# Performance work log

Measured on AMD Instinct MI355X. Metric: run time of the kernel, lower is better.

## Reference

```python
"""One inference step (prompt group + sample group) of a 2-layer hybrid decoder trunk.

Each layer uses Hymba-style parallel head groups. A single combined input projection
w_in (D_MODEL -> PROJ_WIDTH) is partitioned column-wise as
[q | f | i | g | B | C | h]. The first four blocks (each HGRN_WIDTH wide) feed mixer A,
an HGRN2 gated linear recurrence with state expansion: 4 heads of head_dim 128, state
128x128 per head, with a layer-wise growing forget-gate lower bound. The last three
blocks (each CONV_WIDTH wide) feed mixer B, a short gated convolution
y = B * conv3(C * h) with a depthwise causal width-3 convolution. The two group outputs
are concatenated and passed through a single output projection w_out. A dense
squared-ReLU MLP follows. Both sublayers use DeepNorm post-normalisation:
x <- LayerNorm(alpha * x + sublayer(x)).

Inputs:
  x_prompt   (BATCH, SEQ, D_MODEL)             new sequences, positions 0..SEQ-1
  x_sample   (DEC_BATCH, DEC_SEQ, D_MODEL)     new tokens at positions PAST_LEN..PAST_LEN+DEC_SEQ-1
  state_hgrn (DEPTH, DEC_BATCH, HGRN_HEADS, HGRN_HEAD_DIM, HGRN_HEAD_DIM)  HGRN2 matrix states
  state_conv (DEPTH, DEC_BATCH, CONV_K-1, CONV_WIDTH)  last CONV_K-1 conv input rows (C*h)
  weights (stacked over DEPTH).
Returns the tuple:
  (y_prompt          (BATCH, SEQ, D_MODEL),
   y_sample          (DEC_BATCH, DEC_SEQ, D_MODEL),
   new_hgrn_prompt   (DEPTH, BATCH, HGRN_HEADS, HGRN_HEAD_DIM, HGRN_HEAD_DIM),
   new_conv_prompt   (DEPTH, BATCH, CONV_K-1, CONV_WIDTH),
   new_hgrn_sample   (DEPTH, DEC_BATCH, HGRN_HEADS, HGRN_HEAD_DIM, HGRN_HEAD_DIM),
   new_conv_sample   (DEPTH, DEC_BATCH, CONV_K-1, CONV_WIDTH))
"""
import math
import jax
import jax.numpy as jnp
from jax import lax

D_MODEL = 1024
BATCH = 8
SEQ = 2048
DEPTH = 2
DEC_BATCH = 128
DEC_SEQ = 8

MIX_WIDTH = D_MODEL
HGRN_WIDTH = MIX_WIDTH // 2
CONV_WIDTH = MIX_WIDTH - HGRN_WIDTH
HGRN_HEAD_DIM = 128
HGRN_HEADS = HGRN_WIDTH // HGRN_HEAD_DIM
CONV_K = 3
D_FF = 4 * D_MODEL
CHUNK = 64
PROJ_WIDTH = 4 * HGRN_WIDTH + 3 * CONV_WIDTH
SPLITS = (HGRN_WIDTH, 2 * HGRN_WIDTH, 3 * HGRN_WIDTH, 4 * HGRN_WIDTH,
          4 * HGRN_WIDTH + CONV_WIDTH, 4 * HGRN_WIDTH + 2 * CONV_WIDTH)
ALPHA = float((2 * DEPTH) ** 0.25)
BETA = float((8 * DEPTH) ** -0.25)
LN_EPS = 1e-5
RMS_EPS = 1e-6


def _layer_norm(x, g, b):
    xf = x.astype(jnp.float32)
    mu = jnp.mean(xf, axis=-1, keepdims=True)
    xc = xf - mu
    var = jnp.mean(xc * xc, axis=-1, keepdims=True)
    y = xc * lax.rsqrt(var + LN_EPS) * g.astype(jnp.float32) + b.astype(jnp.float32)
    return y.astype(x.dtype)


def _hgrn2(q, log_f, k, v, s0):
    """Per-token causal HGRN2 recurrence evaluated in chunks.
    S_t = diag(f_t) S_{t-1} + k_t outer v_t,  o_t = S_t^T q_t,  k_t = 1 - f_t.
    q, log_f, k: (B, T, H, DK); v: (B, T, H, DV); s0: (B, H, DK, DV); all float32."""
    bsz, t_len, n_h, d_k = q.shape
    d_v = v.shape[-1]
    c = math.gcd(t_len, CHUNK)
    n = t_len // c

    def to_chunks(a):
        return jnp.moveaxis(a.reshape(bsz, n, c, *a.shape[2:]), 1, 0)

    causal = jnp.tril(jnp.ones((c, c), dtype=bool))[None, :, :, None, None]

    def step(s_prev, inp):
        qc, lfc, kc, vc = inp
        b = jnp.cumsum(lfc, axis=1)
        o_inter = jnp.einsum('bthk,bhkv->bthv', qc * jnp.exp(b), s_prev)
        diff = b[:, :, None] - b[:, None, :]
        decay = jnp.exp(jnp.where(causal, diff, -jnp.inf))
        scores = jnp.einsum('bthk,btshk,bshk->bhts', qc, decay, kc)
        o_intra = jnp.einsum('bhts,bshv->bthv', scores, vc)
        b_last = b[:, -1]
        k_dec = kc * jnp.exp(b_last[:, None] - b)
        s_new = jnp.exp(b_last)[..., None] * s_prev + jnp.einsum('bshk,bshv->bhkv', k_dec, vc)
        return s_new, o_inter + o_intra

    s_fin, o = lax.scan(step, s0, (to_chunks(q), to_chunks(log_f), to_chunks(k), to_chunks(v)))
    o = jnp.moveaxis(o, 0, 1).reshape(bsz, t_len, n_h, d_v)
    return o, s_fin


def _layer(x, s_hgrn, conv_buf, lb, w_in, conv_w, onorm_g, w_out,
           ln1_g, ln1_b, w_ff1, w_ff2, ln2_g, ln2_b):
    bsz, t_len, _ = x.shape
    f32 = jnp.float32
    proj = jnp.einsum('btd,dp->btp', x, w_in)
    q, f_pre, i_val, g, gate_b, gate_c, h = jnp.split(proj, SPLITS, axis=-1)

    shp = (bsz, t_len, HGRN_HEADS, HGRN_HEAD_DIM)
    qh = jax.nn.silu(q.astype(f32)).reshape(shp)
    lbh = lb.reshape(HGRN_HEADS, HGRN_HEAD_DIM)
    log_f = jnp.logaddexp(jnp.log(lbh), jnp.log1p(-lbh) + jax.nn.log_sigmoid(f_pre.astype(f32).reshape(shp)))
    kh = -jnp.expm1(log_f)
    vh = i_val.astype(f32).reshape(shp)
    o, s_new = _hgrn2(qh, log_f, kh, vh, s_hgrn.astype(f32))
    o = o * lax.rsqrt(jnp.mean(o * o, axis=-1, keepdims=True) + RMS_EPS)
    o = o.reshape(bsz, t_len, HGRN_WIDTH) * onorm_g.astype(f32) * jax.nn.silu(g.astype(f32))

    u = gate_c * h
    full = jnp.concatenate([conv_buf.astype(u.dtype), u], axis=1)
    conv_out = sum(conv_w[j] * full[:, j:j + t_len] for j in range(CONV_K))
    yc = gate_b * conv_out
    new_buf = full[:, t_len:]

    mix = jnp.einsum('btm,md->btd', jnp.concatenate([o.astype(x.dtype), yc], axis=-1), w_out)
    x = _layer_norm(ALPHA * x + mix, ln1_g, ln1_b)

    hid = jnp.square(jax.nn.relu(jnp.einsum('btd,df->btf', x, w_ff1)))
    x = _layer_norm(ALPHA * x + jnp.einsum('btf,fd->btd', hid, w_ff2), ln2_g, ln2_b)
    return x, s_new, new_buf


def setup_inputs(seed: int = 0) -> dict:
    key = jax.random.key(seed)
    ks = jax.random.split(key, 16)
    nrm = jax.random.normal
    x_prompt = nrm(ks[0], (BATCH, SEQ, D_MODEL), jnp.float32)
    x_sample = nrm(ks[1], (DEC_BATCH, DEC_SEQ, D_MODEL), jnp.float32)
    state_hgrn = 0.5 * nrm(ks[2], (DEPTH, DEC_BATCH, HGRN_HEADS, HGRN_HEAD_DIM, HGRN_HEAD_DIM), jnp.float32)
    state_conv = 0.5 * nrm(ks[3], (DEPTH, DEC_BATCH, CONV_K - 1, CONV_WIDTH), jnp.float32)
    col_scale = jnp.concatenate([
        jnp.ones((2 * HGRN_WIDTH,), jnp.float32), jnp.full((HGRN_WIDTH,), BETA, jnp.float32),
        jnp.ones((HGRN_WIDTH + 2 * CONV_WIDTH,), jnp.float32), jnp.full((CONV_WIDTH,), BETA, jnp.float32)])
    w_in = nrm(ks[4], (DEPTH, D_MODEL, PROJ_WIDTH), jnp.float32) * (D_MODEL ** -0.5) * col_scale
    lb_logits = nrm(ks[5], (DEPTH, HGRN_WIDTH), jnp.float32)
    conv_w = nrm(ks[6], (DEPTH, CONV_K, CONV_WIDTH), jnp.float32) * (CONV_K ** -0.5)
    onorm_g = 1.0 + 0.01 * nrm(ks[7], (DEPTH, HGRN_WIDTH), jnp.float32)
    w_out = nrm(ks[8], (DEPTH, MIX_WIDTH, D_MODEL), jnp.float32) * (MIX_WIDTH ** -0.5) * BETA
    ln1_g = 1.0 + 0.01 * nrm(ks[9], (DEPTH, D_MODEL), jnp.float32)
    ln1_b = 0.01 * nrm(ks[10], (DEPTH, D_MODEL), jnp.float32)
    w_ff1 = nrm(ks[11], (DEPTH, D_MODEL, D_FF), jnp.float32) * (D_MODEL ** -0.5) * BETA
    w_ff2 = nrm(ks[12], (DEPTH, D_FF, D_MODEL), jnp.float32) * (D_FF ** -0.5) * BETA
    ln2_g = 1.0 + 0.01 * nrm(ks[13], (DEPTH, D_MODEL), jnp.float32)
    ln2_b = 0.01 * nrm(ks[14], (DEPTH, D_MODEL), jnp.float32)
    return {"x_prompt": x_prompt, "x_sample": x_sample,
            "state_hgrn": state_hgrn, "state_conv": state_conv,
            "w_in": w_in, "lb_logits": lb_logits, "conv_w": conv_w, "onorm_g": onorm_g,
            "w_out": w_out, "ln1_g": ln1_g, "ln1_b": ln1_b,
            "w_ff1": w_ff1, "w_ff2": w_ff2, "ln2_g": ln2_g, "ln2_b": ln2_b}


def reference(x_prompt, x_sample, state_hgrn, state_conv, w_in, lb_logits, conv_w, onorm_g,
              w_out, ln1_g, ln1_b, w_ff1, w_ff2, ln2_g, ln2_b):
    p = jax.nn.softmax(lb_logits.astype(jnp.float32), axis=0)
    cum = jnp.cumsum(p, axis=0)
    lower_bounds = cum - cum[0:1]

    yp, ys = x_prompt, x_sample
    hp_list, cp_list, hs_list, cs_list = [], [], [], []
    for l in range(DEPTH):
        weights = (w_in[l], conv_w[l], onorm_g[l], w_out[l], ln1_g[l], ln1_b[l],
                   w_ff1[l], w_ff2[l], ln2_g[l], ln2_b[l])
        s0 = jnp.zeros((BATCH, HGRN_HEADS, HGRN_HEAD_DIM, HGRN_HEAD_DIM), jnp.float32)
        b0 = jnp.zeros((BATCH, CONV_K - 1, CONV_WIDTH), x_prompt.dtype)
        yp, hp, cp = _layer(yp, s0, b0, lower_bounds[l], *weights)
        ys, hs, cs = _layer(ys, state_hgrn[l], state_conv[l], lower_bounds[l], *weights)
        hp_list.append(hp.astype(x_prompt.dtype))
        cp_list.append(cp.astype(x_prompt.dtype))
        hs_list.append(hs.astype(state_hgrn.dtype))
        cs_list.append(cs.astype(state_conv.dtype))
    new_hgrn_prompt = jnp.stack(hp_list, axis=0)
    new_conv_prompt = jnp.stack(cp_list, axis=0)
    new_hgrn_sample = jnp.stack(hs_list, axis=0)
    new_conv_sample = jnp.stack(cs_list, axis=0)
    return (yp, ys, new_hgrn_prompt, new_conv_prompt, new_hgrn_sample, new_conv_sample)
```

## Files before the change

### kernel.hip

```cpp
#include <hip/hip_runtime.h>
#include <hip/hip_cooperative_groups.h>
#include <cstdio>
#include <cstdint>
namespace cg = cooperative_groups;
#define MK_N_LAUNCHES 1
#define REPMASK 0
namespace pg8 {
#define PG8_LAS __attribute__((address_space(3)))
typedef unsigned short bf16_t;
typedef short bf16x8 __attribute__((ext_vector_type(8)));
typedef float f32x4 __attribute__((ext_vector_type(4)));
typedef unsigned u32x4 __attribute__((ext_vector_type(4)));
constexpr int BM = 256, BK = 64, HALF = 128, HTB = HALF * BK * 2  , STAGE_BYTES = 8 * HTB, NXCD = 8, WGM = 8;

__host__ __device__ __forceinline__ int lds_byte(int r, int c) { const int st = (r >> 4) * 2 + (c >> 5), rr = r & 15, cc = c & 31, ob = rr * 64 + cc * 2; return st * 1024 + (ob ^ (((ob >> 9) & 1) << 5)); }
__host__ __device__ __forceinline__ void stage_rc(int b, int& R, int& C) { const int st = b / 1024, sb = b % 1024, swz = sb ^ (((sb >> 9) & 1) << 5); R = (st >> 1) * 16 + swz / 64; C = (st & 1) * 32 + (swz % 64) / 2; }
__host__ __device__ __forceinline__ int perm32(int rho) { const int n = rho >> 4, i = rho & 15; return 8 * (i >> 2) + 4 * n + (i & 3); }

struct Unit { int pm, pn, ks; };
struct Gemm { const bf16_t* A; const bf16_t* Bt; int M, N, K, ld; };

struct StaticOrder {
    int nM, nN, nwg, G, c;
    __host__ __device__ void init(int M, int N, int G_, int c_) { nM = M / BM; nN = N / BM; nwg = nM * nN; G = G_; c = c_; }
// ... 327 lines not shown
    const int d0 = remap ? remap_in(n0) : n0;
#pragma unroll 8
    for (int i = 0; i < 32; ++i) { const int kk = 2 * i + (lane >> 5); scr[kk * 33 + (lane & 31)] = W[(size_t)(k0 + kk) * N + n0 + (lane & 31)]; }
    asm volatile("s_waitcnt lgkmcnt(0)" ::: "memory");
    const int c = lane & 7;
#pragma unroll
    for (int j = 0; j < 4; ++j) { const int n = (lane >> 3) + 8 * j; const LAS float* s = scr + (8 * c) * 33 + n;
        u32x4 o; o.x = pk(s[0 * 33], s[1 * 33]); o.y = pk(s[2 * 33], s[3 * 33]); o.z = pk(s[4 * 33], s[5 * 33]); o.w = pk(s[6 * 33], s[7 * 33]);
        *(u32x4*)(WT + (size_t)(d0 + n) * K + k0 + 8 * c) = o; }
    asm volatile("s_waitcnt lgkmcnt(0)" ::: "memory");
}
__device__ __forceinline__ void p0_phase(ldsp lds, const float* const* in, unsigned char* ws, int gw, int ngw, int wave, int lane) {
    LAS float* scr = (LAS float*)(lds + wave * 16384);
    constexpr int I_IN = 16 * 112, I_OUT = 16 * 32, I_F1 = 16 * 128, I_F2 = 64 * 32, I_L = I_IN + I_OUT + I_F1 + I_F2;
    for (int it = gw; it < 2 * I_L; it += ngw) {
        const int l = it / I_L; int r = it % I_L;
        unsigned char* wl = ws + WS_W + (size_t)l * W_LAYER;
        if (r < I_IN) { transpose_item(in[4] + (size_t)l * DM * PW, DM, PW, (bf16*)(wl + W_IN), true, scr, r, lane); continue; } r -= I_IN;
        if (r < I_OUT) { transpose_item(in[8] + (size_t)l * DM * DM, DM, DM, (bf16*)(wl + W_OUT), false, scr, r, lane); continue; } r -= I_OUT;
        if (r < I_F1) { transpose_item(in[11] + (size_t)l * DM * FF, DM, FF, (bf16*)(wl + W_FF1), false, scr, r, lane); continue; } r -= I_F1;
        transpose_item(in[12] + (size_t)l * FF * DM, FF, DM, (bf16*)(wl + W_FF2), false, scr, r, lane);
    }
    bf16* XB = (bf16*)(ws + WS_XB);
    for (int r = gw; r < TT; r += ngw) {
        const float* src = (r < TP) ? in[0] + (size_t)r * DM : in[1] + (size_t)(r - TP) * DM;
#pragma unroll
        for (int j = 0; j < 4; ++j) { const f32x4 v = *(const f32x4*)(src + 4 * lane + 256 * j); u32x2 w; w.x = pk(v[0], v[1]); w.y = pk(v[2], v[3]); *(u32x2*)(XB + (size_t)r * DM + 4 * lane + 256 * j) = w; }
    }
}

constexpr int L_BS = 0, L_QS = 32768, L_KS = 50176, L_KT = 32768, L_VT = 67584, L_ST = 86016, L_PP = 120832, L_SEG = 130048, L_RED = 132096;
constexpr int RS128 = 272, RS64 = 144;

__device__ __forceinline__ void load_cumsum(ldsp lds, const float* LF, int tok0, int h, float (&kk)[16], int tid) {
    LAS float* BS = (LAS float*)(lds + L_BS); LAS float* SEG = (LAS float*)(lds + L_SEG);
#pragma unroll
    for (int j = 0; j < 4; ++j) { const int idx = tid + 512 * j, t = idx >> 5, c4 = idx & 31;
        *(LAS f32x4*)(BS + t * 128 + 4 * c4) = *(const f32x4*)(LF + (size_t)(tok0 + t) * HW + h * 128 + 4 * c4); }
    __syncthreads();
    const int c = tid & 127, sg = tid >> 7;
    float run = 0.f;
#pragma unroll
    for (int i = 0; i < 16; ++i) { const int t = sg * 16 + i; const float lf = BS[t * 128 + c]; kk[i] = -expm1f(lf); run += lf; BS[t * 128 + c] = run; }
    SEG[sg * 128 + c] = run;
    __syncthreads();
    float off = 0.f;
    for (int s = 0; s < sg; ++s) off += SEG[s * 128 + c];
#pragma unroll
    for (int i = 0; i < 16; ++i) BS[(sg * 16 + i) * 128 + c] += off;
    __syncthreads();
}
__device__ __forceinline__ void load_vt(ldsp lds, const bf16* VB, int tok0, int h, int tid) {
    const int c2 = tid & 63, sgp = tid >> 6;
    unsigned w[8];
#pragma unroll
    for (int e = 0; e < 8; ++e) w[e] = *(const unsigned*)(VB + (size_t)(tok0 + 8 * sgp + e) * HW + h * 128 + 2 * c2);
    u32x4 lo, hi;
    lo.x = (w[0] & 0xffffu) | (w[1] << 16); lo.y = (w[2] & 0xffffu) | (w[3] << 16); lo.z = (w[4] & 0xffffu) | (w[5] << 16); lo.w = (w[6] & 0xffffu) | (w[7] << 16);
    hi.x = (w[0] >> 16) | (w[1] & 0xffff0000u); hi.y = (w[2] >> 16) | (w[3] & 0xffff0000u); hi.z = (w[4] >> 16) | (w[5] & 0xffff0000u); hi.w = (w[6] >> 16) | (w[7] & 0xffff0000u);
    *(LAS u32x4*)(lds + L_VT + (2 * c2) * RS64 + 16 * sgp) = lo;
    *(LAS u32x4*)(lds + L_VT + (2 * c2 + 1) * RS64 + 16 * sgp) = hi;
}

__device__ __forceinline__ void h1_prompt_unit(ldsp lds, int unit, const float* LF, const bf16* VB, float* Lbuf, float* DEC, int tid, int wave, int lane) {
    const int bh = unit >> 5, n = unit & 31, b = bh >> 2, h = bh & 3, tok0 = b * SEQ + n * 64;
    float kk[16];
    load_cumsum(lds, LF, tok0, h, kk, tid);
    LAS float* BS = (LAS float*)(lds + L_BS);
    const int c = tid & 127, sg = tid >> 7;
    const float blast = BS[63 * 128 + c];
#pragma unroll
    for (int hf = 0; hf < 2; ++hf) {
        float kd[8];
#pragma unroll
        for (int e = 0; e < 8; ++e) { const int i = hf * 8 + e; kd[e] = kk[i] * __expf(blast - BS[(sg * 16 + i) * 128 + c]); }
        u32x4 w; w.x = pk(kd[0], kd[1]); w.y = pk(kd[2], kd[3]); w.z = pk(kd[4], kd[5]); w.w = pk(kd[6], kd[7]);
        *(LAS u32x4*)(lds + L_KT + c * RS64 + (sg * 16 + hf * 8) * 2) = w;
    }
    if (sg == 0) DEC[unit * 128 + c] = __expf(blast);
    load_vt(lds, VB, tok0, h, tid);
    __syncthreads();
    const int fr = lane & 15, fq = lane >> 4;
    bf16x8 bk[2];
#pragma unroll
    for (int k2 = 0; k2 < 2; ++k2) bk[k2] = *(const LAS bf16x8*)(lds + L_KT + (16 * wave + fr) * RS64 + (32 * k2 + 8 * fq) * 2);
    float* Lu = Lbuf + (size_t)unit * 16384;
#pragma unroll
    for (int mt = 0; mt < 8; ++mt) {
        f32x4 acc = {0.f, 0.f, 0.f, 0.f};
#pragma unroll
        for (int k2 = 0; k2 < 2; ++k2) { const bf16x8 a = *(const LAS bf16x8*)(lds + L_VT + (16 * mt + fr) * RS64 + (32 * k2 + 8 * fq) * 2); acc = MFMA16(a, bk[k2], acc); }
        *(f32x4*)(Lu + (16 * wave + fr) * 128 + 16 * mt + 4 * fq) = acc;
    }
}

__device__ __forceinline__ void h_sample_unit(ldsp lds, int su, int layer, const float* LF, const bf16* QB, const bf16* VB, const bf16* GB, const float* state_hgrn, const float* onorm,
                                              bf16* MIX, float* out, int tid, int wave, int lane) {
    const int b = su >> 2, h = su & 3, R0 = TP + b * 8;
    LAS float* bs = (LAS float*)(lds + 0); LAS float* kkS = (LAS float*)(lds + 4096); LAS float* qq = (LAS float*)(lds + 8192); LAS float* aq = (LAS float*)(lds + 12288);
    LAS float* kd = (LAS float*)(lds + 16384); LAS float* vv = (LAS float*)(lds + 20480); LAS float* sc = (LAS float*)(lds + 24576); LAS float* part = (LAS float*)(lds + 32768);
    {
        const int c = tid & 127, p = tid >> 7;
        if (p == 0) {
            float run = 0.f;
#pragma unroll
            for (int t = 0; t < 8; ++t) { const float lf = LF[(size_t)(R0 + t) * HW + h * 128 + c]; kkS[t * 128 + c] = -expm1f(lf); run += lf; bs[t * 128 + c] = run; }
#pragma unroll
            for (int t = 0; t < 8; ++t) { const float bt = bs[t * 128 + c]; const float q = bf1(QB[(size_t)(R0 + t) * HW + h * 128 + c]);
                qq[t * 128 + c] = q; aq[t * 128 + c] = q * __expf(bt); kd[t * 128 + c] = kkS[t * 128 + c] * __expf(run - bt); }
        } else if (p == 1) {
#pragma unroll
            for (int t = 0; t < 8; ++t) vv[t * 128 + c] = bf1(VB[(size_t)(R0 + t) * HW + h * 128 + c]);
        }
    }
    __syncthreads();
    {
        const int pair = tid >> 3, t = pair >> 3, s = pair & 7, sub = tid & 7;
        float sum = 0.f;
        if (s <= t) {
#pragma unroll
            for (int e = 0; e < 16; ++e) { const int c = sub * 16 + e; sum += qq[t * 128 + c] * __expf(bs[t * 128 + c] - bs[s * 128 + c]) * kkS[s * 128 + c]; }
        }
        sum += __shfl_xor(sum, 1); sum += __shfl_xor(sum, 2); sum += __shfl_xor(sum, 4);
        if (sub == 0) sc[t * 8 + s] = sum;
    }
    __syncthreads();
    {
        const int v4 = tid & 31, kg = tid >> 5;
        const size_t so = (((size_t)layer * 128 + b) * 4 + h) * 16384;
        const float* S0 = state_hgrn + so; float* SN = out + O_HS + so;
        f32x4 op[8];
#pragma unroll
        for (int t = 0; t < 8; ++t) op[t] = (f32x4){0.f, 0.f, 0.f, 0.f};
#pragma unroll
        for (int i = 0; i < 8; ++i) {
            const int k = 8 * kg + i;
            const f32x4 s0 = *(const f32x4*)(S0 + k * 128 + 4 * v4);
#pragma unroll
            for (int t = 0; t < 8; ++t) op[t] += aq[t * 128 + k] * s0;
            f32x4 sn = s0 * __expf(bs[7 * 128 + k]);
#pragma unroll
            for (int s = 0; s < 8; ++s) sn += kd[s * 128 + k] * (*(const LAS f32x4*)(vv + s * 128 + 4 * v4));
            *(f32x4*)(SN + k * 128 + 4 * v4) = sn;
        }
#pragma unroll
        for (int t = 0; t < 8; ++t) {
#pragma unroll
            for (int e = 0; e < 4; ++e) op[t][e] += __shfl_xor(op[t][e], 32);
            if (lane < 32) *(LAS f32x4*)(part + (wave * 8 + t) * 128 + 4 * v4) = op[t];
        }
    }
    __syncthreads();
    {
        const int t = wave, v = 2 * lane;
        float o0 = 0.f, o1 = 0.f;
#pragma unroll
        for (int w = 0; w < 8; ++w) { o0 += part[(w * 8 + t) * 128 + v]; o1 += part[(w * 8 + t) * 128 + v + 1]; }
        for (int s = 0; s <= t; ++s) { const float p = sc[t * 8 + s]; o0 += p * vv[s * 128 + v]; o1 += p * vv[s * 128 + v + 1]; }
        const float rstd = rsqrtf(wave_sum(o0 * o0 + o1 * o1) * (1.f / 128.f) + RMS_EPS);
        const unsigned g = *(const unsigned*)(GB + (size_t)(R0 + t) * HW + h * 128 + v);
        const float on0 = onorm[layer * HW + h * 128 + v], on1 = onorm[layer * HW + h * 128 + v + 1];
        *(unsigned*)(MIX + (size_t)(R0 + t) * DM + h * 128 + v) = pk(o0 * rstd * on0 * bflo(g), o1 * rstd * on1 * bfhi(g));
    }
}

__device__ __forceinline__ void h3_prompt_unit(ldsp lds, int unit, int layer, const float* LF, const bf16* QB, const bf16* VB, const bf16* GB, const float* Sbuf, const float* onorm,
                                               bf16* MIX, int tid, int wave, int lane) {
    const int bh = unit >> 5, n = unit & 31, b = bh >> 2, h = bh & 3, tok0 = b * SEQ + n * 64;
    float kk[16];
    load_cumsum(lds, LF, tok0, h, kk, tid);
    LAS float* BS = (LAS float*)(lds + L_BS);
    {
        const int c = tid & 127, sg = tid >> 7;
        const float bref = BS[31 * 128 + c];
#pragma unroll
        for (int i = 0; i < 16; ++i) {
            const int t = sg * 16 + i; const float bt = BS[t * 128 + c];
            const float q = bf1(QB[(size_t)(tok0 + t) * HW + h * 128 + c]);
            *(LAS bf16*)(lds + L_QS + t * RS128 + 2 * c) = tobf(q * __expf(fminf(bt - bref, 80.f)));
            *(LAS bf16*)(lds + L_KS + t * RS128 + 2 * c) = tobf(kk[i] * __expf(fminf(bref - bt, 80.f)));
        }
    }
    load_vt(lds, VB, tok0, h, tid);
    {
        const int v = tid & 127, kg = tid >> 7;
        const float* Su = Sbuf + (size_t)unit * 16384;
#pragma unroll
        for (int i8 = 0; i8 < 4; ++i8) {
            const int k0 = 32 * kg + 8 * i8;
            float s[8];
#pragma unroll
            for (int e = 0; e < 8; ++e) s[e] = Su[(k0 + e) * 128 + v] * __expf(BS[31 * 128 + k0 + e]);
            u32x4 w; w.x = pk(s[0], s[1]); w.y = pk(s[2], s[3]); w.z = pk(s[4], s[5]); w.w = pk(s[6], s[7]);
            *(LAS u32x4*)(lds + L_ST + v * RS128 + k0 * 2) = w;
        }
    }
    __syncthreads();
    const int fr = lane & 15, fq = lane >> 4, tm = wave >> 1;
    {
        const int ts0 = (wave & 1) * 2;
        f32x4 sc[2] = {{0.f, 0.f, 0.f, 0.f}, {0.f, 0.f, 0.f, 0.f}};
#pragma unroll
        for (int k2 = 0; k2 < 4; ++k2) {
            const bf16x8 a = *(const LAS bf16x8*)(lds + L_QS + (16 * tm + fr) * RS128 + (32 * k2 + 8 * fq) * 2);
#pragma unroll
            for (int i = 0; i < 2; ++i) { const bf16x8 bb = *(const LAS bf16x8*)(lds + L_KS + (16 * (ts0 + i) + fr) * RS128 + (32 * k2 + 8 * fq) * 2); sc[i] = MFMA16(a, bb, sc[i]); }
        }
#pragma unroll
        for (int i = 0; i < 2; ++i)
#pragma unroll
            for (int j = 0; j < 4; ++j) { const int t = 16 * tm + 4 * fq + j, s = 16 * (ts0 + i) + fr;
                *(LAS bf16*)(lds + L_PP + t * RS64 + 2 * s) = tobf((s <= t) ? sc[i][j] : 0.f); }
    }
    __syncthreads();
    const int vh = wave & 1;
    f32x4 o[4];
#pragma unroll
    for (int i = 0; i < 4; ++i) o[i] = (f32x4){0.f, 0.f, 0.f, 0.f};
#pragma unroll
    for (int k2 = 0; k2 < 4; ++k2) {
        const bf16x8 bq = *(const LAS bf16x8*)(lds + L_QS + (16 * tm + fr) * RS128 + (32 * k2 + 8 * fq) * 2);
#pragma unroll
        for (int i = 0; i < 4; ++i) { const bf16x8 a = *(const LAS bf16x8*)(lds + L_ST + (16 * (4 * vh + i) + fr) * RS128 + (32 * k2 + 8 * fq) * 2); o[i] = MFMA16(a, bq, o[i]); }
    }
#pragma unroll
    for (int k2 = 0; k2 < 2; ++k2) {
        const bf16x8 bp = *(const LAS bf16x8*)(lds + L_PP + (16 * tm + fr) * RS64 + (32 * k2 + 8 * fq) * 2);
#pragma unroll
        for (int i = 0; i < 4; ++i) { const bf16x8 a = *(const LAS bf16x8*)(lds + L_VT + (16 * (4 * vh + i) + fr) * RS64 + (32 * k2 + 8 * fq) * 2); o[i] = MFMA16(a, bp, o[i]); }
    }
    float ss = 0.f;
#pragma unroll
    for (int i = 0; i < 4; ++i) ss += (o[i][0] * o[i][0] + o[i][1] * o[i][1]) + (o[i][2] * o[i][2] + o[i][3] * o[i][3]);
    ss += __shfl_xor(ss, 16); ss += __shfl_xor(ss, 32);
    LAS float* RED = (LAS float*)(lds + L_RED);
    if (fq == 0) RED[vh * 64 + 16 * tm + fr] = ss;
    __syncthreads();
    const float rstd = rsqrtf((RED[16 * tm + fr] + RED[64 + 16 * tm + fr]) * (1.f / 128.f) + RMS_EPS);
    const size_t row = (size_t)(tok0 + 16 * tm + fr);
#pragma unroll
    for (int i = 0; i < 4; ++i) {
        const int vc = h * 128 + 16 * (4 * vh + i) + 4 * fq;
        const u32x2 g = *(const u32x2*)(GB + row * HW + vc);
        const f32x4 on = *(const f32x4*)(onorm + layer * HW + vc);
        u32x2 w; w.x = pk(o[i][0] * rstd * on[0] * bflo(g.x), o[i][1] * rstd * on[1] * bfhi(g.x)); w.y = pk(o[i][2] * rstd * on[2] * bflo(g.y), o[i][3] * rstd * on[3] * bfhi(g.y));
        *(u32x2*)(MIX + row * DM + vc) = w;
    }
}

__device__ __forceinline__ void h2_phase(int layer, float* Lbuf, const float* DEC, float* out, const bf16* UB, const bf16* BB, const float* state_conv, const float* conv_w, bf16* MIX, int gtid, int ngt) {
    for (int g = gtid; g < 32 * 4096; g += ngt) {
        const int bh = g >> 12, k = (g >> 5) & 127, v4 = g & 31;
        f32x4 S = {0.f, 0.f, 0.f, 0.f};
        float* Lp = Lbuf + (size_t)bh * 32 * 16384 + k * 128 + 4 * v4;
        const float* dp = DEC + bh * 32 * 128 + k;
        f32x4 l0[8], l1[8]; float d0[8], d1[8];
#pragma unroll
        for (int j = 0; j < 8; ++j) { l0[j] = *(const f32x4*)(Lp + (size_t)j * 16384); d0[j] = dp[j * 128]; }
#pragma unroll
        for (int n0 = 0; n0 < NCHUNK; n0 += 16) {
#pragma unroll
            for (int j = 0; j < 8; ++j) { l1[j] = *(const f32x4*)(Lp + (size_t)(n0 + 8 + j) * 16384); d1[j] = dp[(n0 + 8 + j) * 128]; }
#pragma unroll
            for (int j = 0; j < 8; ++j) { *(f32x4*)(Lp + (size_t)(n0 + j) * 16384) = S; S = S * d0[j] + l0[j]; }
            if (n0 + 16 < NCHUNK) {
#pragma unroll
                for (int j = 0; j < 8; ++j) { l0[j] = *(const f32x4*)(Lp + (size_t)(n0 + 16 + j) * 16384); d0[j] = dp[(n0 + 16 + j) * 128]; }
            }
#pragma unroll
            for (int j = 0; j < 8; ++j) { *(f32x4*)(Lp + (size_t)(n0 + 8 + j) * 16384) = S; S = S * d1[j] + l1[j]; }
        }
        *(f32x4*)(out + O_HP + ((size_t)layer * 32 + bh) * 16384 + k * 128 + 4 * v4) = S;
    }
    for (int g = gtid; g < TT * 64; g += ngt) {
        const int r = g >> 6, c = (g & 63) * 8;
        int t, bsm = -1, row0;
        if (r < TP) { t = r & (SEQ - 1); row0 = r - t; } else { const int q = r - TP; t = q & 7; bsm = q >> 3; row0 = r - t; }
        float u0[8], u1[8], u2[8];
        { const u32x4 w = *(const u32x4*)(UB + (size_t)r * HW + c); u2[0] = bflo(w.x); u2[1] = bfhi(w.x); u2[2] = bflo(w.y); u2[3] = bfhi(w.y); u2[4] = bflo(w.z); u2[5] = bfhi(w.z); u2[6] = bflo(w.w); u2[7] = bfhi(w.w); }
// ... 134 lines not shown
    }
    __syncthreads();
}

struct Args { const float* in[15]; float* out; unsigned char* ws; int ph_lo, ph_hi; };
__global__ void __launch_bounds__(512, 2) mk_fwd(Args a) {
    extern __shared__ __attribute__((aligned(16))) unsigned char lds_raw[];
    ldsp lds = (ldsp)lds_raw;
    cg::grid_group grid = cg::this_grid();
    const int G = gridDim.x, bx = blockIdx.x;
    volatile LAS unsigned* bst = (volatile LAS unsigned*)(lds + LDS_BYTES - 64);
    if (threadIdx.x < 2) bst[threadIdx.x] = 0u;
    __syncthreads();
    const XcdBarrier bar = xcd_barrier_post((unsigned*)a.ws + CW_BAR, bst);
    for (int ph = a.ph_lo; ph < a.ph_hi; ++ph) {
        int tid = threadIdx.x; asm volatile("" : "+v"(tid));
        unsigned char* ws = a.ws; asm volatile("" : "+s"(ws));
        float* out = a.out; asm volatile("" : "+s"(out));
        const int lane = tid & 63, wave = __builtin_amdgcn_readfirstlane(tid >> 6);
        const int gw = bx * 8 + wave, ngw = G * 8;
        bf16* XB = (bf16*)(ws + WS_XB); bf16* MIX = (bf16*)(ws + WS_MIX); bf16* X1 = (bf16*)out; float* Lbuf = out; float* DEC = (float*)(ws + WS_DEC);
        bf16* QB = (bf16*)(ws + WS_QB); float* LF = (float*)(ws + WS_LF); bf16* VB = (bf16*)(ws + WS_VB); bf16* GB = (bf16*)(ws + WS_GB); bf16* BB = (bf16*)(ws + WS_BB); bf16* UB = (bf16*)(ws + WS_UB);
        bf16* HID = (bf16*)(ws + WS_HID);
        if (ph == 0 && (PHMASK & 512)) {
            p0_phase(lds, a.in, ws, gw, ngw, wave, lane);
        } else {
            const int layer = (ph - 1) / 9, kind = (ph - 1) % 9;
            const unsigned char* wl = ws + WS_W + (size_t)layer * W_LAYER;
            if (kind == 0 && (PHMASK & 1)) {
                pg8::Gemm g{(const bf16*)XB, (const bf16*)(wl + W_IN), TT, PW, DM, DM}; pg8::StaticOrder S; S.init(TT, PW, G, bx);
                EpiProj E{QB, VB, GB, BB, UB, LF, a.in[5], layer};
                pg8::gemm_phase<EpiProj, pg8::StaticOrder, true, true>(lds, g, S, E);
            } else if (kind == 1 && (PHMASK & 2)) {
                for (int u = bx; u < NPU + NSU; u += G) {
                    __syncthreads();
                    if (u < NPU) h1_prompt_unit(lds, u, LF, VB, Lbuf, DEC, tid, wave, lane);
                    else h_sample_unit(lds, u - NPU, layer, LF, QB, VB, GB, a.in[2], a.in[7], MIX, out, tid, wave, lane);
                }
            } else if (kind == 2 && (PHMASK & 4)) {
                h2_phase(layer, Lbuf, DEC, out, UB, BB, a.in[3], a.in[6], MIX, bx * 512 + tid, G * 512);
            } else if (kind == 3 && (PHMASK & 8)) {
                for (int u = bx; u < NPU; u += G) { __syncthreads(); h3_prompt_unit(lds, u, layer, LF, QB, VB, GB, Lbuf, a.in[7], MIX, tid, wave, lane); }
            } else if ((kind == 4 || kind == 7) && (PHMASK & 16)) {
                const bool second = (kind == 7);
                const bf16* Aop = second ? (const bf16*)HID : (const bf16*)MIX; const bf16* Bop = (const bf16*)(wl + (second ? W_FF2 : W_OUT)); const int Kfull = second ? FF : DM;
                {
                    pg8::Gemm g{Aop, Bop, TP, DM, Kfull, Kfull}; pg8::StaticOrder S; S.init(TP, DM, G, bx);
                    EpiRes E{second ? (const bf16*)X1 : (const bf16*)XB, second ? XB : X1};
                    pg8::gemm_phase<EpiRes, pg8::StaticOrder, true, true>(lds, g, S, E);
                }
                {
                    const int nsplit = second ? NSPLIT4 : NSPLIT2;
                    pg8::Gemm g{Aop, Bop, TT, DM, Kfull / nsplit, Kfull}; pg8::SplitOrder S; S.init(TP / 256, TS / 256, DM, nsplit, G, bx);
                    EpiPart E{(float*)(ws + (second ? WS_PART4 : WS_PART2)), second ? (const bf16*)X1 : (const bf16*)XB};
                    pg8::gemm_phase<EpiPart, pg8::SplitOrder, true, true>(lds, g, S, E);
                }
            } else if (kind == 5 && (PHMASK & 32)) {
                ln_phase(X1, (const float*)(ws + WS_PART2), NSPLIT2, a.in[9] + layer * DM, a.in[10] + layer * DM, nullptr, gw, ngw, lane);
            } else if (kind == 6 && (PHMASK & 64)) {
                pg8::Gemm g{(const bf16*)X1, (const bf16*)(wl + W_FF1), TT, FF, DM, DM}; pg8::StaticOrder S; S.init(TT, FF, G, bx);
                EpiRelu2 E{HID};
                pg8::gemm_phase<EpiRelu2, pg8::StaticOrder, true, true>(lds, g, S, E);
            } else if (PHMASK & 256) {
                ln_phase(XB, (const float*)(ws + WS_PART4), NSPLIT4, a.in[13] + layer * DM, a.in[14] + layer * DM, (layer == 1) ? out + O_Y : nullptr, gw, ngw, lane);
            }
        }
        if (ph + 1 < a.ph_hi) { if (ph == a.ph_lo) grid.sync(); else xcd_barrier(bar); }
    }
}

extern "C" void kernel_launch(void* const* d_in, const int* in_sizes, int n_in, void* d_out, int out_size, void* d_ws, size_t ws_size, hipStream_t stream) {
    static int grid = 0;
    if (grid == 0) {
        if (n_in != 15 || in_sizes[0] != TP * DM || (size_t)out_size != O_END || ws_size < WS_END) {
            fprintf(stderr, "kernel_launch: unexpected shapes (n_in %d in0 %d out %d ws %zu); nothing launched\n", n_in, n_in > 0 ? in_sizes[0] : -1, out_size, ws_size); grid = -1; return; }
// ... 21 lines not shown
```

Before: 1.573 ms.

## Software-prefetch next unit's global loads into registers in HGRN chunk phases

Restructures the HGRN prompt chunk phases (h1 and h3) into persistent per-block loops that issue the global loads for the next unit (log-forget values, V, Q, carried state, gate) into registers while the current unit computes. The goal is to hide global memory latency behind MFMA and LDS work. The sample unit also loads its initial state into registers early, and expm1f is swapped for the cheaper 1-__expf. The cost is much higher register pressure, which may lower occupancy or cause spills, and 1-__expf is less accurate than expm1f for small inputs.

```diff
diff --git a/kernel.hip b/kernel.hip
--- a/kernel.hip
+++ b/kernel.hip
@@ -383,16 +383,46 @@
 constexpr int L_BS = 0, L_QS = 32768, L_KS = 50176, L_KT = 32768, L_VT = 67584, L_ST = 86016, L_PP = 120832, L_SEG = 130048, L_RED = 132096;
 constexpr int RS128 = 272, RS64 = 144;
 
-__device__ __forceinline__ void load_cumsum(ldsp lds, const float* LF, int tok0, int h, float (&kk)[16], int tid) {
+struct HPre { f32x4 lf[4]; unsigned v[8]; };
+struct H3Pre { HPre b; u32x4 q[2]; float s[32]; u32x2 g[4]; };
+__device__ __forceinline__ void hpre_issue(HPre& P, int unit, const float* LF, const bf16* VB, int tid) {
+    const int bh = unit >> 5, n = unit & 31, b = bh >> 2, h = bh & 3, tok0 = b * SEQ + n * 64;
+#pragma unroll
+    for (int j = 0; j < 4; ++j) { const int idx = tid + 512 * j, t = idx >> 5, c4 = idx & 31; P.lf[j] = *(const f32x4*)(LF + (size_t)(tok0 + t) * HW + h * 128 + 4 * c4); }
+    const int c2 = tid & 63, sgp = tid >> 6;
+#pragma unroll
+    for (int e = 0; e < 8; ++e) P.v[e] = *(const unsigned*)(VB + (size_t)(tok0 + 8 * sgp + e) * HW + h * 128 + 2 * c2);
+}
+__device__ __forceinline__ void h3pre_issue(H3Pre& P, int unit, const float* LF, const bf16* QB, const bf16* VB, const bf16* GB, const float* Sbuf, int tid, int wave, int lane) {
+    hpre_issue(P.b, unit, LF, VB, tid);
+    const int bh = unit >> 5, n = unit & 31, b = bh >> 2, h = bh & 3, tok0 = b * SEQ + n * 64;
+#pragma unroll
+    for (int j = 0; j < 2; ++j) { const int idx = tid + 512 * j, t = idx >> 4, c8 = idx & 15; P.q[j] = *(const u32x4*)(QB + (size_t)(tok0 + t) * HW + h * 128 + 8 * c8); }
+    const float* Su = Sbuf + (size_t)unit * 16384 + (tid & 127) + (size_t)(32 * (tid >> 7)) * 128;
+#pragma unroll
+    for (int i = 0; i < 32; ++i) P.s[i] = Su[i * 128];
+    const int fr = lane & 15, fq = lane >> 4, tm = wave >> 1, vh = wave & 1;
+    const size_t row = (size_t)(tok0 + 16 * tm + fr);
+#pragma unroll
+    for (int i = 0; i < 4; ++i) P.g[i] = *(const u32x2*)(GB + row * HW + h * 128 + 16 * (4 * vh + i) + 4 * fq);
+}
+__device__ __forceinline__ void stage_cumsum(ldsp lds, const HPre& P, float (&kk)[16], int tid) {
     LAS float* BS = (LAS float*)(lds + L_BS); LAS float* SEG = (LAS float*)(lds + L_SEG);
 #pragma unroll
-    for (int j = 0; j < 4; ++j) { const int idx = tid + 512 * j, t = idx >> 5, c4 = idx & 31;
-        *(LAS f32x4*)(BS + t * 128 + 4 * c4) = *(const f32x4*)(LF + (size_t)(tok0 + t) * HW + h * 128 + 4 * c4); }
+    for (int j = 0; j < 4; ++j) { const int idx = tid + 512 * j, t = idx >> 5, c4 = idx & 31; *(LAS f32x4*)(BS + t * 128 + 4 * c4) = P.lf[j]; }
+    {
+        const int c2 = tid & 63, sgp = tid >> 6; const unsigned* w = P.v;
+        u32x4 lo, hi;
+        lo.x = (w[0] & 0xffffu) | (w[1] << 16); lo.y = (w[2] & 0xffffu) | (w[3] << 16); lo.z = (w[4] & 0xffffu) | (w[5] << 16); lo.w = (w[6] & 0xffffu) | (w[7] << 16);
+        hi.x = (w[0] >> 16) | (w[1] & 0xffff0000u); hi.y = (w[2] >> 16) | (w[3] & 0xffff0000u); hi.z = (w[4] >> 16) | (w[5] & 0xffff0000u); hi.w = (w[6] >> 16) | (w[7] & 0xffff0000u);
+        *(LAS u32x4*)(lds + L_VT + (2 * c2) * RS64 + 16 * sgp) = lo;
+        *(LAS u32x4*)(lds + L_VT + (2 * c2 + 1) * RS64 + 16 * sgp) = hi;
+    }
     __syncthreads();
     const int c = tid & 127, sg = tid >> 7;
     float run = 0.f;
 #pragma unroll
-    for (int i = 0; i < 16; ++i) { const int t = sg * 16 + i; const float lf = BS[t * 128 + c]; kk[i] = -expm1f(lf); run += lf; BS[t * 128 + c] = run; }
+    for (int i = 0; i < 16; ++i) { const int t = sg * 16 + i; const float lf = BS[t * 128 + c]; kk[i] = 1.f - __expf(lf); run += lf; BS[t * 128 + c] = run; }
     SEG[sg * 128 + c] = run;
     __syncthreads();
     float off = 0.f;
@@ -401,53 +431,51 @@
     for (int i = 0; i < 16; ++i) BS[(sg * 16 + i) * 128 + c] += off;
     __syncthreads();
 }
-__device__ __forceinline__ void load_vt(ldsp lds, const bf16* VB, int tok0, int h, int tid) {
-    const int c2 = tid & 63, sgp = tid >> 6;
-    unsigned w[8];
-#pragma unroll
-    for (int e = 0; e < 8; ++e) w[e] = *(const unsigned*)(VB + (size_t)(tok0 + 8 * sgp + e) * HW + h * 128 + 2 * c2);
-    u32x4 lo, hi;
-    lo.x = (w[0] & 0xffffu) | (w[1] << 16); lo.y = (w[2] & 0xffffu) | (w[3] << 16); lo.z = (w[4] & 0xffffu) | (w[5] << 16); lo.w = (w[6] & 0xffffu) | (w[7] << 16);
-    hi.x = (w[0] >> 16) | (w[1] & 0xffff0000u); hi.y = (w[2] >> 16) | (w[3] & 0xffff0000u); hi.z = (w[4] >> 16) | (w[5] & 0xffff0000u); hi.w = (w[6] >> 16) | (w[7] & 0xffff0000u);
-    *(LAS u32x4*)(lds + L_VT + (2 * c2) * RS64 + 16 * sgp) = lo;
-    *(LAS u32x4*)(lds + L_VT + (2 * c2 + 1) * RS64 + 16 * sgp) = hi;
-}
-
-__device__ __forceinline__ void h1_prompt_unit(ldsp lds, int unit, const float* LF, const bf16* VB, float* Lbuf, float* DEC, int tid, int wave, int lane) {
-    const int bh = unit >> 5, n = unit & 31, b = bh >> 2, h = bh & 3, tok0 = b * SEQ + n * 64;
-    float kk[16];
-    load_cumsum(lds, LF, tok0, h, kk, tid);
-    LAS float* BS = (LAS float*)(lds + L_BS);
-    const int c = tid & 127, sg = tid >> 7;
-    const float blast = BS[63 * 128 + c];
-#pragma unroll
-    for (int hf = 0; hf < 2; ++hf) {
-        float kd[8];
-#pragma unroll
-        for (int e = 0; e < 8; ++e) { const int i = hf * 8 + e; kd[e] = kk[i] * __expf(blast - BS[(sg * 16 + i) * 128 + c]); }
-        u32x4 w; w.x = pk(kd[0], kd[1]); w.y = pk(kd[2], kd[3]); w.z = pk(kd[4], kd[5]); w.w = pk(kd[6], kd[7]);
-        *(LAS u32x4*)(lds + L_KT + c * RS64 + (sg * 16 + hf * 8) * 2) = w;
-    }
-    if (sg == 0) DEC[unit * 128 + c] = __expf(blast);
-    load_vt(lds, VB, tok0, h, tid);
-    __syncthreads();
-    const int fr = lane & 15, fq = lane >> 4;
-    bf16x8 bk[2];
-#pragma unroll
-    for (int k2 = 0; k2 < 2; ++k2) bk[k2] = *(const LAS bf16x8*)(lds + L_KT + (16 * wave + fr) * RS64 + (32 * k2 + 8 * fq) * 2);
-    float* Lu = Lbuf + (size_t)unit * 16384;
-#pragma unroll
-    for (int mt = 0; mt < 8; ++mt) {
-        f32x4 acc = {0.f, 0.f, 0.f, 0.f};
-#pragma unroll
-        for (int k2 = 0; k2 < 2; ++k2) { const bf16x8 a = *(const LAS bf16x8*)(lds + L_VT + (16 * mt + fr) * RS64 + (32 * k2 + 8 * fq) * 2); acc = MFMA16(a, bk[k2], acc); }
-        *(f32x4*)(Lu + (16 * wave + fr) * 128 + 16 * mt + 4 * fq) = acc;
+
+__device__ __forceinline__ void h1_prompt_units(ldsp lds, int u0, int G, const float* LF, const bf16* VB, float* Lbuf, float* DEC, int tid, int wave, int lane) {
+    if (u0 >= NPU) return;
+    HPre P; hpre_issue(P, u0, LF, VB, tid);
+    for (int unit = u0; unit < NPU; unit += G) {
+        __syncthreads();
+        float kk[16];
+        stage_cumsum(lds, P, kk, tid);
+        if (unit + G < NPU) hpre_issue(P, unit + G, LF, VB, tid);
+        LAS float* BS = (LAS float*)(lds + L_BS);
+        const int c = tid & 127, sg = tid >> 7;
+        const float blast = BS[63 * 128 + c];
+#pragma unroll
+        for (int hf = 0; hf < 2; ++hf) {
+            float kd[8];
+#pragma unroll
+            for (int e = 0; e < 8; ++e) { const int i = hf * 8 + e; kd[e] = kk[i] * __expf(blast - BS[(sg * 16 + i) * 128 + c]); }
+            u32x4 w; w.x = pk(kd[0], kd[1]); w.y = pk(kd[2], kd[3]); w.z = pk(kd[4], kd[5]); w.w = pk(kd[6], kd[7]);
+            *(LAS u32x4*)(lds + L_KT + c * RS64 + (sg * 16 + hf * 8) * 2) = w;
+        }
+        if (sg == 0) DEC[unit * 128 + c] = __expf(blast);
+        __syncthreads();
+        const int fr = lane & 15, fq = lane >> 4;
+        bf16x8 bk[2];
+#pragma unroll
+        for (int k2 = 0; k2 < 2; ++k2) bk[k2] = *(const LAS bf16x8*)(lds + L_KT + (16 * wave + fr) * RS64 + (32 * k2 + 8 * fq) * 2);
+        float* Lu = Lbuf + (size_t)unit * 16384;
+#pragma unroll
+        for (int mt = 0; mt < 8; ++mt) {
+            f32x4 acc = {0.f, 0.f, 0.f, 0.f};
+#pragma unroll
+            for (int k2 = 0; k2 < 2; ++k2) { const bf16x8 a = *(const LAS bf16x8*)(lds + L_VT + (16 * mt + fr) * RS64 + (32 * k2 + 8 * fq) * 2); acc = MFMA16(a, bk[k2], acc); }
+            *(f32x4*)(Lu + (16 * wave + fr) * 128 + 16 * mt + 4 * fq) = acc;
+        }
     }
 }
 
 __device__ __forceinline__ void h_sample_unit(ldsp lds, int su, int layer, const float* LF, const bf16* QB, const bf16* VB, const bf16* GB, const float* state_hgrn, const float* onorm,
                                               bf16* MIX, float* out, int tid, int wave, int lane) {
     const int b = su >> 2, h = su & 3, R0 = TP + b * 8;
+    const size_t so = (((size_t)layer * 128 + b) * 4 + h) * 16384;
+    f32x4 s0r[8];
+    { const float* S0p = state_hgrn + so + (size_t)(8 * (tid >> 5)) * 128 + 4 * (tid & 31);
+#pragma unroll
+      for (int i = 0; i < 8; ++i) s0r[i] = *(const f32x4*)(S0p + i * 128); }
     LAS float* bs = (LAS float*)(lds + 0); LAS float* kkS = (LAS float*)(lds + 4096); LAS float* qq = (LAS float*)(lds + 8192); LAS float* aq = (LAS float*)(lds + 12288);
     LAS float* kd = (LAS float*)(lds + 16384); LAS float* vv = (LAS float*)(lds + 20480); LAS float* sc = (LAS float*)(lds + 24576); LAS float* part = (LAS float*)(lds + 32768);
     {
@@ -455,7 +483,7 @@
         if (p == 0) {
             float run = 0.f;
 #pragma unroll
-            for (int t = 0; t < 8; ++t) { const float lf = LF[(size_t)(R0 + t) * HW + h * 128 + c]; kkS[t * 128 + c] = -expm1f(lf); run += lf; bs[t * 128 + c] = run; }
+            for (int t = 0; t < 8; ++t) { const float lf = LF[(size_t)(R0 + t) * HW + h * 128 + c]; kkS[t * 128 + c] = 1.f - __expf(lf); run += lf; bs[t * 128 + c] = run; }
 #pragma unroll
             for (int t = 0; t < 8; ++t) { const float bt = bs[t * 128 + c]; const float q = bf1(QB[(size_t)(R0 + t) * HW + h * 128 + c]);
                 qq[t * 128 + c] = q; aq[t * 128 + c] = q * __expf(bt); kd[t * 128 + c] = kkS[t * 128 + c] * __expf(run - bt); }
@@ -478,15 +506,14 @@
     __syncthreads();
     {
         const int v4 = tid & 31, kg = tid >> 5;
-        const size_t so = (((size_t)layer * 128 + b) * 4 + h) * 16384;
-        const float* S0 = state_hgrn + so; float* SN = out + O_HS + so;
+        float* SN = out + O_HS + so;
         f32x4 op[8];
 #pragma unroll
         for (int t = 0; t < 8; ++t) op[t] = (f32x4){0.f, 0.f, 0.f, 0.f};
 #pragma unroll
         for (int i = 0; i < 8; ++i) {
             const int k = 8 * kg + i;
-            const f32x4 s0 = *(const f32x4*)(S0 + k * 128 + 4 * v4);
+            const f32x4 s0 = s0r[i];
 #pragma unroll
             for (int t = 0; t < 8; ++t) op[t] += aq[t * 128 + k] * s0;
             f32x4 sn = s0 * __expf(bs[7 * 128 + k]);
@@ -515,87 +542,95 @@
     }
 }
 
-__device__ __forceinline__ void h3_prompt_unit(ldsp lds, int unit, int layer, const float* LF, const bf16* QB, const bf16* VB, const bf16* GB, const float* Sbuf, const float* onorm,
-                                               bf16* MIX, int tid, int wave, int lane) {
-    const int bh = unit >> 5, n = unit & 31, b = bh >> 2, h = bh & 3, tok0 = b * SEQ + n * 64;
-    float kk[16];
-    load_cumsum(lds, LF, tok0, h, kk, tid);
-    LAS float* BS = (LAS float*)(lds + L_BS);
-    {
-        const int c = tid & 127, sg = tid >> 7;
-        const float bref = BS[31 * 128 + c];
-#pragma unroll
-        for (int i = 0; i < 16; ++i) {
-            const int t = sg * 16 + i; const float bt = BS[t * 128 + c];
-            const float q = bf1(QB[(size_t)(tok0 + t) * HW + h * 128 + c]);
-            *(LAS bf16*)(lds + L_QS + t * RS128 + 2 * c) = tobf(q * __expf(fminf(bt - bref, 80.f)));
-            *(LAS bf16*)(lds + L_KS + t * RS128 + 2 * c) = tobf(kk[i] * __expf(fminf(bref - bt, 80.f)));
-        }
-    }
-    load_vt(lds, VB, tok0, h, tid);
-    {
-        const int v = tid & 127, kg = tid >> 7;
-        const float* Su = Sbuf + (size_t)unit * 16384;
-#pragma unroll
-        for (int i8 = 0; i8 < 4; ++i8) {
-            const int k0 = 32 * kg + 8 * i8;
-            float s[8];
-#pragma unroll
-            for (int e = 0; e < 8; ++e) s[e] = Su[(k0 + e) * 128 + v] * __expf(BS[31 * 128 + k0 + e]);
-            u32x4 w; w.x = pk(s[0], s[1]); w.y = pk(s[2], s[3]); w.z = pk(s[4], s[5]); w.w = pk(s[6], s[7]);
-            *(LAS u32x4*)(lds + L_ST + v * RS128 + k0 * 2) = w;
-        }
-    }
-    __syncthreads();
-    const int fr = lane & 15, fq = lane >> 4, tm = wave >> 1;
-    {
-        const int ts0 = (wave & 1) * 2;
-        f32x4 sc[2] = {{0.f, 0.f, 0.f, 0.f}, {0.f, 0.f, 0.f, 0.f}};
+__device__ __forceinline__ void h3_prompt_units(ldsp lds, int u0, int G, int layer, const float* LF, const bf16* QB, const bf16* VB, const bf16* GB, const float* Sbuf, const float* onorm,
+                                                bf16* MIX, int tid, int wave, int lane) {
+    if (u0 >= NPU) return;
+    H3Pre P; h3pre_issue(P, u0, LF, QB, VB, GB, Sbuf, tid, wave, lane);
+    for (int unit = u0; unit < NPU; unit += G) {
+        const int bh = unit >> 5, n = unit & 31, b = bh >> 2, h = bh & 3, tok0 = b * SEQ + n * 64;
+        __syncthreads();
+#pragma unroll
+        for (int j = 0; j < 2; ++j) { const int idx = tid + 512 * j, t = idx >> 4, c8 = idx & 15; *(LAS u32x4*)(lds + L_QS + t * RS128 + 16 * c8) = P.q[j]; }
+        float kk[16];
+        stage_cumsum(lds, P.b, kk, tid);
+        LAS float* BS = (LAS float*)(lds + L_BS);
+        {
+            const int c = tid & 127, sg = tid >> 7;
+            const float bref = BS[31 * 128 + c];
+#pragma unroll
+            for (int i = 0; i < 16; ++i) {
+                const int t = sg * 16 + i; const float bt = BS[t * 128 + c];
+                const float q = bf1(*(const LAS bf16*)(lds + L_QS + t * RS128 + 2 * c));
+                *(LAS bf16*)(lds + L_QS + t * RS128 + 2 * c) = tobf(q * __expf(fminf(bt - bref, 80.f)));
+                *(LAS bf16*)(lds + L_KS + t * RS128 + 2 * c) = tobf(kk[i] * __expf(fminf(bref - bt, 80.f)));
+            }
+        }
+        {
+            const int v = tid & 127, kg = tid >> 7;
+#pragma unroll
+            for (int i8 = 0; i8 < 4; ++i8) {
+                const int k0 = 32 * kg + 8 * i8;
+                float sv[8];
+#pragma unroll
+                for (int e = 0; e < 8; ++e) sv[e] = P.s[8 * i8 + e] * __expf(BS[31 * 128 + k0 + e]);
+                u32x4 w; w.x = pk(sv[0], sv[1]); w.y = pk(sv[2], sv[3]); w.z = pk(sv[4], sv[5]); w.w = pk(sv[6], sv[7]);
+                *(LAS u32x4*)(lds + L_ST + v * RS128 + k0 * 2) = w;
+            }
+        }
+        u32x2 gc[4];
+#pragma unroll
+        for (int i = 0; i < 4; ++i) gc[i] = P.g[i];
+        if (unit + G < NPU) h3pre_issue(P, unit + G, LF, QB, VB, GB, Sbuf, tid, wave, lane);
+        __syncthreads();
+        const int fr = lane & 15, fq = lane >> 4, tm = wave >> 1;
+        {
+            const int ts0 = (wave & 1) * 2;
+            f32x4 sc[2] = {{0.f, 0.f, 0.f, 0.f}, {0.f, 0.f, 0.f, 0.f}};
+#pragma unroll
+            for (int k2 = 0; k2 < 4; ++k2) {
+                const bf16x8 a = *(const LAS bf16x8*)(lds + L_QS + (16 * tm + fr) * RS128 + (32 * k2 + 8 * fq) * 2);
+#pragma unroll
+                for (int i = 0; i < 2; ++i) { const bf16x8 bb = *(const LAS bf16x8*)(lds + L_KS + (16 * (ts0 + i) + fr) * RS128 + (32 * k2 + 8 * fq) * 2); sc[i] = MFMA16(a, bb, sc[i]); }
+            }
+#pragma unroll
+            for (int i = 0; i < 2; ++i)
+#pragma unroll
+                for (int j = 0; j < 4; ++j) { const int t = 16 * tm + 4 * fq + j, s2 = 16 * (ts0 + i) + fr;
+                    *(LAS bf16*)(lds + L_PP + t * RS64 + 2 * s2) = tobf((s2 <= t) ? sc[i][j] : 0.f); }
+        }
+        __syncthreads();
+        const int vh = wave & 1;
+        f32x4 o[4];
+#pragma unroll
+        for (int i = 0; i < 4; ++i) o[i] = (f32x4){0.f, 0.f, 0.f, 0.f};
 #pragma unroll
         for (int k2 = 0; k2 < 4; ++k2) {
-            const bf16x8 a = *(const LAS bf16x8*)(lds + L_QS + (16 * tm + fr) * RS128 + (32 * k2 + 8 * fq) * 2);
-#pragma unroll
-            for (int i = 0; i < 2; ++i) { const bf16x8 bb = *(const LAS bf16x8*)(lds + L_KS + (16 * (ts0 + i) + fr) * RS128 + (32 * k2 + 8 * fq) * 2); sc[i] = MFMA16(a, bb, sc[i]); }
-        }
-#pragma unroll
-        for (int i = 0; i < 2; ++i)
-#pragma unroll
-            for (int j = 0; j < 4; ++j) { const int t = 16 * tm + 4 * fq + j, s = 16 * (ts0 + i) + fr;
-                *(LAS bf16*)(lds + L_PP + t * RS64 + 2 * s) = tobf((s <= t) ? sc[i][j] : 0.f); }
-    }
-    __syncthreads();
-    const int vh = wave & 1;
-    f32x4 o[4];
-#pragma unroll
-    for (int i = 0; i < 4; ++i) o[i] = (f32x4){0.f, 0.f, 0.f, 0.f};
-#pragma unroll
-    for (int k2 = 0; k2 < 4; ++k2) {
-        const bf16x8 bq = *(const LAS bf16x8*)(lds + L_QS + (16 * tm + fr) * RS128 + (32 * k2 + 8 * fq) * 2);
-#pragma unroll
-        for (int i = 0; i < 4; ++i) { const bf16x8 a = *(const LAS bf16x8*)(lds + L_ST + (16 * (4 * vh + i) + fr) * RS128 + (32 * k2 + 8 * fq) * 2); o[i] = MFMA16(a, bq, o[i]); }
-    }
-#pragma unroll
-    for (int k2 = 0; k2 < 2; ++k2) {
-        const bf16x8 bp = *(const LAS bf16x8*)(lds + L_PP + (16 * tm + fr) * RS64 + (32 * k2 + 8 * fq) * 2);
-#pragma unroll
-        for (int i = 0; i < 4; ++i) { const bf16x8 a = *(const LAS bf16x8*)(lds + L_VT + (16 * (4 * vh + i) + fr) * RS64 + (32 * k2 + 8 * fq) * 2); o[i] = MFMA16(a, bp, o[i]); }
-    }
-    float ss = 0.f;
-#pragma unroll
-    for (int i = 0; i < 4; ++i) ss += (o[i][0] * o[i][0] + o[i][1] * o[i][1]) + (o[i][2] * o[i][2] + o[i][3] * o[i][3]);
-    ss += __shfl_xor(ss, 16); ss += __shfl_xor(ss, 32);
-    LAS float* RED = (LAS float*)(lds + L_RED);
-    if (fq == 0) RED[vh * 64 + 16 * tm + fr] = ss;
-    __syncthreads();
-    const float rstd = rsqrtf((RED[16 * tm + fr] + RED[64 + 16 * tm + fr]) * (1.f / 128.f) + RMS_EPS);
-    const size_t row = (size_t)(tok0 + 16 * tm + fr);
-#pragma unroll
-    for (int i = 0; i < 4; ++i) {
-        const int vc = h * 128 + 16 * (4 * vh + i) + 4 * fq;
-        const u32x2 g = *(const u32x2*)(GB + row * HW + vc);
-        const f32x4 on = *(const f32x4*)(onorm + layer * HW + vc);
-        u32x2 w; w.x = pk(o[i][0] * rstd * on[0] * bflo(g.x), o[i][1] * rstd * on[1] * bfhi(g.x)); w.y = pk(o[i][2] * rstd * on[2] * bflo(g.y), o[i][3] * rstd * on[3] * bfhi(g.y));
-        *(u32x2*)(MIX + row * DM + vc) = w;
+            const bf16x8 bq = *(const LAS bf16x8*)(lds + L_QS + (16 * tm + fr) * RS128 + (32 * k2 + 8 * fq) * 2);
+#pragma unroll
+            for (int i = 0; i < 4; ++i) { const bf16x8 a = *(const LAS bf16x8*)(lds + L_ST + (16 * (4 * vh + i) + fr) * RS128 + (32 * k2 + 8 * fq) * 2); o[i] = MFMA16(a, bq, o[i]); }
+        }
+#pragma unroll
+        for (int k2 = 0; k2 < 2; ++k2) {
+            const bf16x8 bp = *(const LAS bf16x8*)(lds + L_PP + (16 * tm + fr) * RS64 + (32 * k2 + 8 * fq) * 2);
+#pragma unroll
+            for (int i = 0; i < 4; ++i) { const bf16x8 a = *(const LAS bf16x8*)(lds + L_VT + (16 * (4 * vh + i) + fr) * RS64 + (32 * k2 + 8 * fq) * 2); o[i] = MFMA16(a, bp, o[i]); }
+        }
+        float ss = 0.f;
+#pragma unroll
+        for (int i = 0; i < 4; ++i) ss += (o[i][0] * o[i][0] + o[i][1] * o[i][1]) + (o[i][2] * o[i][2] + o[i][3] * o[i][3]);
+        ss += __shfl_xor(ss, 16); ss += __shfl_xor(ss, 32);
+        LAS float* RED = (LAS float*)(lds + L_RED);
+        if (fq == 0) RED[vh * 64 + 16 * tm + fr] = ss;
+        __syncthreads();
+        const float rstd = rsqrtf((RED[16 * tm + fr] + RED[64 + 16 * tm + fr]) * (1.f / 128.f) + RMS_EPS);
+        const size_t row = (size_t)(tok0 + 16 * tm + fr);
+#pragma unroll
+        for (int i = 0; i < 4; ++i) {
+            const int vc = h * 128 + 16 * (4 * vh + i) + 4 * fq;
+            const f32x4 on = *(const f32x4*)(onorm + layer * HW + vc);
+            u32x2 w; w.x = pk(o[i][0] * rstd * on[0] * bflo(gc[i].x), o[i][1] * rstd * on[1] * bfhi(gc[i].x)); w.y = pk(o[i][2] * rstd * on[2] * bflo(gc[i].y), o[i][3] * rstd * on[3] * bfhi(gc[i].y));
+            *(u32x2*)(MIX + row * DM + vc) = w;
+        }
     }
 }
 
@@ -796,15 +831,12 @@
                 EpiProj E{QB, VB, GB, BB, UB, LF, a.in[5], layer};
                 pg8::gemm_phase<EpiProj, pg8::StaticOrder, true, true>(lds, g, S, E);
             } else if (kind == 1 && (PHMASK & 2)) {
-                for (int u = bx; u < NPU + NSU; u += G) {
-                    __syncthreads();
-                    if (u < NPU) h1_prompt_unit(lds, u, LF, VB, Lbuf, DEC, tid, wave, lane);
-                    else h_sample_unit(lds, u - NPU, layer, LF, QB, VB, GB, a.in[2], a.in[7], MIX, out, tid, wave, lane);
-                }
+                h1_prompt_units(lds, bx, G, LF, VB, Lbuf, DEC, tid, wave, lane);
+                for (int u = bx + ((NPU - bx + G - 1) / G) * G; u < NPU + NSU; u += G) { __syncthreads(); h_sample_unit(lds, u - NPU, layer, LF, QB, VB, GB, a.in[2], a.in[7], MIX, out, tid, wave, lane); }
             } else if (kind == 2 && (PHMASK & 4)) {
                 h2_phase(layer, Lbuf, DEC, out, UB, BB, a.in[3], a.in[6], MIX, bx * 512 + tid, G * 512);
             } else if (kind == 3 && (PHMASK & 8)) {
-                for (int u = bx; u < NPU; u += G) { __syncthreads(); h3_prompt_unit(lds, u, layer, LF, QB, VB, GB, Lbuf, a.in[7], MIX, tid, wave, lane); }
+                h3_prompt_units(lds, bx, G, layer, LF, QB, VB, GB, Lbuf, a.in[7], MIX, tid, wave, lane);
             } else if ((kind == 4 || kind == 7) && (PHMASK & 16)) {
                 const bool second = (kind == 7);
                 const bf16* Aop = second ? (const bf16*)HID : (const bf16*)MIX; const bf16* Bop = (const bf16*)(wl + (second ? W_FF2 : W_OUT)); const int Kfull = second ? FF : DM;
```

New measurement: 1.468 ms. -6.6%, faster.
